# Optimization experiments

Hardware: AMD Instinct MI355X
Metric: run time of the kernel (lower is better)

Reference implementation:

```python
import math
import jax
import jax.numpy as jnp
from jax import lax


D_MODEL = 1024
BATCH = 4
SEQ = 4096
DEPTH = 4

GRID_W = 64
CTX_LEN = 256
QBLOCK = 128

DIFF_HEADS = 4
DIFF_QK_DIM = 64
DIFF_V_DIM = 2 * DIFF_QK_DIM
DIFF_WIDTH = DIFF_HEADS * DIFF_V_DIM

S5_WIDTH = 512
S5_GROUP = 16
S5_GROUPS = S5_WIDTH // S5_GROUP
S5_STATE = 64

WIN_Q_HEADS = 8
WIN_KV_HEADS = 2
WIN_HEAD_DIM = 64
WIN_GROUP = WIN_Q_HEADS // WIN_KV_HEADS
WIN_WIDTH = WIN_Q_HEADS * WIN_HEAD_DIM
WINDOW = 128

ROPE_DIM = 64
N_BRANCHES = 3
D_FF = 4 * D_MODEL
ROPE_BASE = 10000.0
EPS = 1e-6
NEG_INF = -1e30

IN_WIDTHS = (2 * DIFF_HEADS * DIFF_QK_DIM, 2 * DIFF_HEADS * DIFF_QK_DIM, DIFF_WIDTH, S5_WIDTH,
             WIN_WIDTH, WIN_KV_HEADS * WIN_HEAD_DIM, WIN_KV_HEADS * WIN_HEAD_DIM, N_BRANCHES * D_MODEL)
D_IN = sum(IN_WIDTHS)


def _in_offsets():
    offs, acc = [], 0
    for w in IN_WIDTHS[:-1]:
        acc += w
        offs.append(acc)
    return offs


def rms_norm(x, g):
    xf = x.astype(jnp.float32)
    y = xf * lax.rsqrt(jnp.mean(jnp.square(xf), -1, keepdims=True) + EPS)
    return (y * g.astype(jnp.float32)).astype(x.dtype)


def axial_rope(rows, head_dim):
    n_freq = head_dim // 4
    inv = ROPE_BASE ** (-jnp.arange(n_freq, dtype=jnp.float32) / n_freq)
    r = jnp.repeat(jnp.arange(rows, dtype=jnp.float32), GRID_W)
    col = jnp.tile(jnp.arange(GRID_W, dtype=jnp.float32), rows)
    ang = jnp.concatenate([r[:, None] * inv, col[:, None] * inv], -1)
    return jnp.cos(ang), jnp.sin(ang)


def apply_rope(x, cos, sin):
    bshape = (1, x.shape[1]) + (1,) * (x.ndim - 3) + (cos.shape[-1],)
    cos = cos.reshape(bshape)
    sin = sin.reshape(bshape)
    x1, x2 = jnp.split(x.astype(jnp.float32), 2, -1)
    return jnp.concatenate([x1 * cos - x2 * sin, x2 * cos + x1 * sin], -1).astype(x.dtype)


def diff_attention(q_lat, k_lat, v_lat, q_ctx, k_ctx, v_ctx, cos, sin, q_g, k_g, lam, lam_init, out_g, need_ctx):
    b, n, _ = q_lat.shape
    nc = q_ctx.shape[1]
    sh = (2, DIFF_HEADS, DIFF_QK_DIM)
    scale = DIFF_QK_DIM ** -0.5
    ql = apply_rope(rms_norm(q_lat.reshape((b, n) + sh), q_g), cos, sin)
    kl = apply_rope(rms_norm(k_lat.reshape((b, n) + sh), k_g), cos, sin)
    kc = rms_norm(k_ctx.reshape((b, nc) + sh), k_g)
    vl = v_lat.reshape(b, n, DIFF_HEADS, DIFF_V_DIM)
    vc = v_ctx.reshape(b, nc, DIFF_HEADS, DIFF_V_DIM)
    k_all = jnp.concatenate([kc, kl], 1)
    v_all = jnp.concatenate([vc, vl], 1)

    def attend(q, k, v):
        s = jnp.einsum('bqmhd,bkmhd->bmhqk', q, k).astype(jnp.float32) * scale
        p = jax.nn.softmax(s, -1)
        p = p[:, 0] - lam * p[:, 1]
        return jnp.einsum('bhqk,bkhe->bqhe', p.astype(v.dtype), v)

    def post(o, length):
        o = rms_norm(o, out_g) * (1.0 - lam_init)
        return o.reshape(b, length, DIFF_WIDTH)

    nb = n // QBLOCK
    q_blocks = ql.reshape((b, nb, QBLOCK) + sh).swapaxes(0, 1)
    o = lax.map(lambda qb: attend(qb, k_all, v_all), q_blocks)
    y_lat = post(o.swapaxes(0, 1).reshape(b, n, DIFF_HEADS, DIFF_V_DIM), n)
    y_ctx = None
    if need_ctx:
        qc = rms_norm(q_ctx.reshape((b, nc) + sh), q_g)
        y_ctx = post(attend(qc, kc, vc), nc)
    return y_lat, y_ctx


def window_gqa(q_lat, k_lat, v_lat, q_ctx, k_ctx, v_ctx, cos, sin, q_g, k_g, sink, need_ctx):
    b, n, _ = q_lat.shape
    nc = q_ctx.shape[1]
    scale = WIN_HEAD_DIM ** -0.5
    ql = apply_rope(rms_norm(q_lat.reshape(b, n, WIN_KV_HEADS, WIN_GROUP, WIN_HEAD_DIM), q_g), cos, sin)
    kl = apply_rope(rms_norm(k_lat.reshape(b, n, WIN_KV_HEADS, WIN_HEAD_DIM), k_g), cos, sin)
    vl = v_lat.reshape(b, n, WIN_KV_HEADS, WIN_HEAD_DIM)
    kc = rms_norm(k_ctx.reshape(b, nc, WIN_KV_HEADS, WIN_HEAD_DIM), k_g)
    vc = v_ctx.reshape(b, nc, WIN_KV_HEADS, WIN_HEAD_DIM)
    sink_l = sink.astype(jnp.float32).reshape(WIN_KV_HEADS, WIN_GROUP)

    nb = n // QBLOCK
    qb = ql.reshape(b, nb, QBLOCK, WIN_KV_HEADS, WIN_GROUP, WIN_HEAD_DIM)
    pad = ((0, 0), (QBLOCK, QBLOCK), (0, 0), (0, 0))
    kp = jnp.pad(kl, pad).reshape(b, nb + 2, QBLOCK, WIN_KV_HEADS, WIN_HEAD_DIM)
    vp = jnp.pad(vl, pad).reshape(b, nb + 2, QBLOCK, WIN_KV_HEADS, WIN_HEAD_DIM)
    k_band = jnp.concatenate([kp[:, :-2], kp[:, 1:-1], kp[:, 2:]], 2)
    v_band = jnp.concatenate([vp[:, :-2], vp[:, 1:-1], vp[:, 2:]], 2)
    qi = jnp.arange(QBLOCK)
    sj = jnp.arange(3 * QBLOCK)
    key_pos = jnp.arange(nb)[:, None] * QBLOCK - QBLOCK + sj[None, :]
    rel = sj[None, :] - QBLOCK - qi[:, None]
    valid = (jnp.abs(rel) <= WINDOW)[None] & ((key_pos >= 0) & (key_pos < n))[:, None, :]

    s_band = jnp.einsum('bnqkgd,bnskd->bnkgqs', qb, k_band).astype(jnp.float32) * scale
    s_band = jnp.where(valid[None, :, None, None], s_band, NEG_INF)
    s_ctx = jnp.einsum('bnqkgd,bskd->bnkgqs', qb, kc).astype(jnp.float32) * scale
    s_sink = jnp.broadcast_to(sink_l[None, None, :, :, None, None], s_ctx.shape[:-1] + (1,))
    p = jax.nn.softmax(jnp.concatenate([s_ctx, s_band, s_sink], -1), -1).astype(vl.dtype)
    o = (jnp.einsum('bnkgqs,bskd->bnqkgd', p[..., :nc], vc)
         + jnp.einsum('bnkgqs,bnskd->bnqkgd', p[..., nc:nc + 3 * QBLOCK], v_band))
    y_lat = o.reshape(b, n, WIN_WIDTH)
    y_ctx = None
    if need_ctx:
        qc = rms_norm(q_ctx.reshape(b, nc, WIN_KV_HEADS, WIN_GROUP, WIN_HEAD_DIM), q_g)
        s = jnp.einsum('bqkgd,bskd->bkgqs', qc, kc).astype(jnp.float32) * scale
        s_sk = jnp.broadcast_to(sink_l[None, :, :, None, None], s.shape[:-1] + (1,))
        pc = jax.nn.softmax(jnp.concatenate([s, s_sk], -1), -1).astype(vc.dtype)
        y_ctx = jnp.einsum('bkgqs,bskd->bqkgd', pc[..., :nc], vc).reshape(b, nc, WIN_WIDTH)
    return y_lat, y_ctx


def s5_discretize(lam_re, lam_im, log_dt, b_re, b_im):
    dt = jnp.exp(log_dt)[:, None]
    mag = jnp.exp(lam_re * dt)
    ang = lam_im * dt
    a_re = mag * jnp.cos(ang)
    a_im = mag * jnp.sin(ang)
    den = jnp.square(lam_re) + jnp.square(lam_im)
    n_re = a_re - 1.0
    f_re = (n_re * lam_re + a_im * lam_im) / den
    f_im = (a_im * lam_re - n_re * lam_im) / den
    bb_re = f_re[..., None] * b_re - f_im[..., None] * b_im
    bb_im = f_re[..., None] * b_im + f_im[..., None] * b_re
    return a_re, a_im, bb_re, bb_im


def _ssm_combine(left, right):
    a1r, a1i, b1r, b1i = left
    a2r, a2i, b2r, b2i = right
    return (a2r * a1r - a2i * a1i, a2r * a1i + a2i * a1r,
            a2r * b1r - a2i * b1i + b2r, a2r * b1i + a2i * b1r + b2i)


def s5_scan(a_re, a_im, bu_re, bu_im, reverse, init=None):
    if init is not None:
        idx = bu_re.shape[1] - 1 if reverse else 0
        s_re, s_im = init
        bu_re = bu_re.at[:, idx].add(a_re * s_re - a_im * s_im)
        bu_im = bu_im.at[:, idx].add(a_re * s_im + a_im * s_re)
    ar = jnp.broadcast_to(a_re, bu_re.shape)
    ai = jnp.broadcast_to(a_im, bu_re.shape)
    _, _, s_re, s_im = lax.associative_scan(_ssm_combine, (ar, ai, bu_re, bu_im), reverse=reverse, axis=1)
    return s_re, s_im


def s5_readout(c_re, c_im, s_re, s_im):
    y = jnp.einsum('ghp,blgp->blgh', c_re, s_re) - jnp.einsum('ghp,blgp->blgh', c_im, s_im)
    return y.reshape(y.shape[0], y.shape[1], S5_WIDTH)


def s5_mixer(u_lat, u_ctx, lam_re, lam_im, log_dt, b_re, b_im, c_re, c_im, d_skip, w_glu, need_ctx):
    f32 = jnp.float32
    b, n, _ = u_lat.shape
    nc = u_ctx.shape[1]
    ul = u_lat.astype(f32).reshape(b, n, S5_GROUPS, S5_GROUP)
    uc = u_ctx.astype(f32).reshape(b, nc, S5_GROUPS, S5_GROUP)
    dsk = d_skip.astype(f32)
    y_lat = u_lat.astype(f32) * dsk
    y_ctx = u_ctx.astype(f32) * dsk if need_ctx else None
    for direction, reverse in ((0, False), (1, True)):
        a_re, a_im, bb_re, bb_im = s5_discretize(lam_re[direction].astype(f32), lam_im[direction].astype(f32),
                                                 log_dt[direction].astype(f32), b_re[direction].astype(f32),
                                                 b_im[direction].astype(f32))
        cr = c_re[direction].astype(f32)
        ci = c_im[direction].astype(f32)
        cs_re, cs_im = s5_scan(a_re, a_im, jnp.einsum('gph,blgh->blgp', bb_re, uc),
                               jnp.einsum('gph,blgh->blgp', bb_im, uc), reverse)
        edge = 0 if reverse else nc - 1
        ls_re, ls_im = s5_scan(a_re, a_im, jnp.einsum('gph,blgh->blgp', bb_re, ul),
                               jnp.einsum('gph,blgh->blgp', bb_im, ul), reverse,
                               init=(cs_re[:, edge], cs_im[:, edge]))
        y_lat = y_lat + s5_readout(cr, ci, ls_re, ls_im)
        if need_ctx:
            y_ctx = y_ctx + s5_readout(cr, ci, cs_re, cs_im)

    def glu(y):
        g = jax.nn.gelu(y.astype(u_lat.dtype))
        return g * jax.nn.sigmoid(g @ w_glu)

    return glu(y_lat), (glu(y_ctx) if need_ctx else None)


def setup_inputs(seed: int = 0) -> dict:
    key = jax.random.key(seed)
    ks = iter(jax.random.split(key, 48))
    f32 = jnp.float32

    def nrm(shape, scale):
        return jax.random.normal(next(ks), shape, f32) * scale

    def gain(shape):
        return 1.0 + nrm(shape, 0.02)

    L, D = DEPTH, D_MODEL
    G, P, HG = S5_GROUPS, S5_STATE, S5_GROUP
    n_idx = jnp.arange(P, dtype=f32)
    return {
        'x': nrm((BATCH, SEQ, D), 1.0),
        'c': nrm((BATCH, D), 1.0),
        'ctx': nrm((BATCH, CTX_LEN, D), 1.0),
        'c_ctx': nrm((D,), 1.0),
        'w_mod': nrm((L, D, 6 * D), 0.5 * D ** -0.5),
        'b_mod': nrm((L, 6 * D), 0.02),
        'norm1_g': gain((L, D)),
        'norm2_g': gain((L, D)),
        'w_in': nrm((L, D, D_IN), D ** -0.5),
        'diff_q_norm_g': gain((L, DIFF_QK_DIM)),
# ... rest of the reference not shown
```

## Files before the change

### kernel.hip

```cpp
#include <hip/hip_runtime.h>
#include <hip/hip_cooperative_groups.h>
#include <cstdio>
#include <cstdint>
namespace cg = cooperative_groups;

typedef unsigned short bf16_t;
typedef short bf16x8 __attribute__((ext_vector_type(8)));
typedef short bf16x4 __attribute__((ext_vector_type(4)));
typedef float f32x4 __attribute__((ext_vector_type(4)));
typedef float f32x2 __attribute__((ext_vector_type(2)));
typedef unsigned u32x4 __attribute__((ext_vector_type(4)));
typedef unsigned u32x2 __attribute__((ext_vector_type(2)));
typedef __bf16 bf2_t __attribute__((ext_vector_type(2)));

#define DI __device__ __forceinline__
#define MFMA16(a, b, c) __builtin_amdgcn_mfma_f32_16x16x32_bf16((a), (b), (c), 0, 0, 0)

constexpr int D = 1024, NB = 4, SEQ = 4096, DEPTH = 4, CTX = 256, POS = CTX + SEQ  ;
constexpr int NLAT = NB * SEQ  , NCTX = NB * CTX  , NTOK = NLAT + NCTX  ;
constexpr int DIN = 5888, DFF = 4096;
constexpr float EPS = 1e-6f;
constexpr float LOG2E = 1.4426950408889634f;
constexpr int NCH = POS / 32;

// ... 28 lines not shown
constexpr size_t OFF_EB = OFF_GB + (size_t)NTOK * 512 * 2;
constexpr size_t OFF_END = OFF_EB + (size_t)NB * 32 * 2 * (NCH + 8) * 64 * 8;
constexpr size_t OFF_BAR = OFF_END;
constexpr size_t BAR_BYTES = 16384;
constexpr size_t WS_NEED = OFF_BAR + BAR_BYTES;
constexpr size_t OFF_M = OFF_QD;
constexpr size_t OFF_U = OFF_R1;
static_assert((size_t)NTOK * DFF * 2 <= OFF_END - OFF_R1, "u alias");

struct Params {
  const float *x, *c, *ctx, *c_ctx, *w_mod, *b_mod, *norm1_g, *norm2_g, *w_in;
  const float *dq_g, *dk_g, *lq1, *lk1, *lq2, *lk2, *dout_g;
  const float *s5_lre, *s5_lim, *s5_ldt, *s5_bre, *s5_bim, *s5_cre, *s5_cim, *s5_d, *s5_wglu;
  const float *wq_g, *wk_g, *w_sink;
  const float *w_pd, *w_ps, *w_pw, *w_out, *w_ff1, *w_ff2;
  float* out;
  unsigned char* ws;
};

DI int get_tid() { int t = threadIdx.x; asm volatile("" : "+v"(t)); return t; }
DI int get_bid() { int b = blockIdx.x; asm volatile("" : "+s"(b)); return b; }
DI unsigned pack2(float lo, float hi) { f32x2 v = {lo, hi}; bf2_t r = __builtin_convertvector(v, bf2_t); return __builtin_bit_cast(unsigned, r); }
DI float sigmoidf_(float x) { return 1.0f / (1.0f + __expf(-x)); }
DI float gelu_tanh(float x) { const float z = 0.7978845608028654f * (x + 0.044715f * x * x * x); const float e = __expf(2.0f * z); const float t = 1.0f - 2.0f / (e + 1.0f); return 0.5f * x * (1.0f + t); }
DI f32x4 ld_bf4(const bf16_t* p_) { const u32x2 r = *(const u32x2*)p_; f32x4 v; v[0] = __uint_as_float(r[0] << 16); v[1] = __uint_as_float(r[0] & 0xffff0000u); v[2] = __uint_as_float(r[1] << 16); v[3] = __uint_as_float(r[1] & 0xffff0000u); return v; }
DI float xshfl(float v, int m) { return __shfl_xor(v, m, 64); }

constexpr int SMEM_BYTES = 65552;
constexpr int LDT = 72;

DI u32x4 gload_async(const void* ptr) { u32x4 r; asm volatile("global_load_dwordx4 %0, %1, off" : "=v"(r) : "v"(ptr) : "memory"); return r; }
#define VM_WAIT8(N, R, Q) asm volatile("s_waitcnt vmcnt(" #N ")" : "+v"(R[0]), "+v"(R[1]), "+v"(R[2]), "+v"(R[3]), "+v"(Q[0]), "+v"(Q[1]), "+v"(Q[2]), "+v"(Q[3]) :: "memory")
DI void gemm_mainloop(f32x4 (&acc)[4][4], const bf16_t* __restrict__ A, int lda, const bf16_t* __restrict__ B, int ldb, int K, bf16_t* As, bf16_t* Bs) {
  const int tid = get_tid(), lane = tid & 63, wid = tid >> 6, wr = wid >> 1, wc = wid & 1, lr = lane & 15, lg = lane >> 4;
  const int crow = tid >> 3, ckc = (tid & 7) * 8;
  constexpr int TB = 128 * 64;
  const int swc = (((tid & 7) ^ (crow & 7)) * 8);
  u32x4 ra0[4], rb0[4], ra1[4], rb1[4];
  const bf16_t* Ap = A + (size_t)crow * lda + ckc; const bf16_t* Bp = B + (size_t)crow * ldb + ckc;
#define GM_LOAD(RA, RB, KOFF) do { _Pragma("unroll") for (int i = 0; i < 4; ++i) { RA[i] = gload_async(Ap + (size_t)(i * 32) * lda + (KOFF)); RB[i] = gload_async(Bp + (size_t)(i * 32) * ldb + (KOFF)); } } while (0)
#define GM_STORE(RA, RB, BUF) do { _Pragma("unroll") for (int i = 0; i < 4; ++i) { *(u32x4*)(As + (BUF) * 2 * TB + (crow + i * 32) * 64 + swc) = RA[i]; *(u32x4*)(As + (BUF) * 2 * TB + TB + (crow + i * 32) * 64 + swc) = RB[i]; } } while (0)
#define GM_COMPUTE(BUF) do { const bf16_t* as_ = As + (BUF) * 2 * TB; const bf16_t* bs_ = as_ + TB; \
    _Pragma("unroll") for (int ks = 0; ks < 2; ++ks) { bf16x8 af[4], bfr[4]; const int co_ = ((ks * 4 + lg) ^ (lr & 7)) * 8; \
      _Pragma("unroll") for (int mi = 0; mi < 4; ++mi) af[mi] = *(const bf16x8*)(as_ + (wr * 64 + mi * 16 + lr) * 64 + co_); \
      _Pragma("unroll") for (int ni = 0; ni < 4; ++ni) bfr[ni] = *(const bf16x8*)(bs_ + (wc * 64 + ni * 16 + lr) * 64 + co_); \
      _Pragma("unroll") for (int mi = 0; mi < 4; ++mi) _Pragma("unroll") for (int ni = 0; ni < 4; ++ni) acc[mi][ni] = MFMA16(bfr[ni], af[mi], acc[mi][ni]); } } while (0)
  asm volatile("s_waitcnt vmcnt(0)" ::: "memory");
  GM_LOAD(ra0, rb0, 0); GM_LOAD(ra1, rb1, 64);
  __syncthreads();
  VM_WAIT8(8, ra0, rb0); GM_STORE(ra0, rb0, 0); GM_LOAD(ra0, rb0, (128 < K ? 128 : 0));
  __syncthreads();
  for (int k0 = 0; k0 < K; k0 += 128) {
    const int kn1 = k0 + 192 < K ? k0 + 192 : 0, kn0 = k0 + 256 < K ? k0 + 256 : 0;
    VM_WAIT8(8, ra1, rb1); GM_STORE(ra1, rb1, 1); GM_LOAD(ra1, rb1, kn1);
    GM_COMPUTE(0); __syncthreads();
    VM_WAIT8(8, ra0, rb0); GM_STORE(ra0, rb0, 0); GM_LOAD(ra0, rb0, kn0);
    GM_COMPUTE(1); __syncthreads();
  }
  VM_WAIT8(0, ra0, rb0); VM_WAIT8(0, ra1, rb1);
#undef GM_LOAD
#undef GM_STORE
#undef GM_COMPUTE
}
DI void zero_acc(f32x4 (&acc)[4][4]) {
#pragma unroll
  for (int mi = 0; mi < 4; ++mi)
#pragma unroll
    for (int ni = 0; ni < 4; ++ni) acc[mi][ni] = (f32x4){0.f, 0.f, 0.f, 0.f};
}

DI void convert_tile(const float* __restrict__ src, int K, int N, bf16_t* __restrict__ dst, int kt, int nt, float* tile) {
  const int tid = get_tid();
  { const int r = tid >> 4, c4 = (tid & 15) * 4;
#pragma unroll
    for (int i = 0; i < 4; ++i) { const int k = r + i * 16; const f32x4 v = *(const f32x4*)(src + (size_t)(kt * 64 + k) * N + nt * 64 + c4);
      tile[k * 65 + c4 + 0] = v[0]; tile[k * 65 + c4 + 1] = v[1]; tile[k * 65 + c4 + 2] = v[2]; tile[k * 65 + c4 + 3] = v[3]; } }
  __syncthreads();
  { const int n = tid >> 2, kc = (tid & 3) * 16; u32x4 o0, o1;
#pragma unroll
    for (int q = 0; q < 4; ++q) { o0[q] = pack2(tile[(kc + 2 * q) * 65 + n], tile[(kc + 2 * q + 1) * 65 + n]); o1[q] = pack2(tile[(kc + 8 + 2 * q) * 65 + n], tile[(kc + 8 + 2 * q + 1) * 65 + n]); }
    bf16_t* d = dst + (size_t)(nt * 64 + n) * K + kt * 64 + kc; *(u32x4*)d = o0; *(u32x4*)(d + 8) = o1; }
  __syncthreads();
}
DI void convert_layer(const Params& p, int l, unsigned char* smem) {
  float* tile = (float*)smem;
  unsigned char* ws = p.ws;
  for (int t = get_bid(); t < 4224; t += gridDim.x) {
    const float* src; bf16_t* dst; int K, N, idx;
    if (t < 1472) { idx = t; src = p.w_in + (size_t)l * D * DIN; K = D; N = DIN; dst = (bf16_t*)(ws + OFF_W_IN); }
    else if (t < 1536) { idx = t - 1472; src = p.s5_wglu + (size_t)l * 512 * 512; K = 512; N = 512; dst = (bf16_t*)(ws + OFF_W_GLU); }
    else if (t < 1664) { idx = t - 1536; src = p.w_pd + (size_t)l * 512 * D; K = 512; N = D; dst = (bf16_t*)(ws + OFF_W_PD); }
    else if (t < 1792) { idx = t - 1664; src = p.w_ps + (size_t)l * 512 * D; K = 512; N = D; dst = (bf16_t*)(ws + OFF_W_PS); }
    else if (t < 1920) { idx = t - 1792; src = p.w_pw + (size_t)l * 512 * D; K = 512; N = D; dst = (bf16_t*)(ws + OFF_W_PW); }
    else if (t < 2176) { idx = t - 1920; src = p.w_out + (size_t)l * D * D; K = D; N = D; dst = (bf16_t*)(ws + OFF_W_OUT); }
    else if (t < 3200) { idx = t - 2176; src = p.w_ff1 + (size_t)l * D * DFF; K = D; N = DFF; dst = (bf16_t*)(ws + OFF_W_FF1); }
    else { idx = t - 3200; src = p.w_ff2 + (size_t)l * DFF * D; K = DFF; N = D; dst = (bf16_t*)(ws + OFF_W_FF2); }
    const int nts = N / 64; convert_tile(src, K, N, dst, idx / nts, idx % nts, tile);
  }
}

DI void phase0_misc(const Params& p, unsigned char* smem) {
  unsigned char* ws = p.ws;
  const int tid = get_tid();
  { f32x4* h4 = (f32x4*)(ws + OFF_H); const f32x4* x4 = (const f32x4*)p.x; const f32x4* c4 = (const f32x4*)p.ctx;
    const size_t nx = (size_t)NLAT * D / 4, nc = (size_t)NCTX * D / 4;
    for (size_t i = (size_t)get_bid() * 256 + tid; i < nx + nc; i += (size_t)gridDim.x * 256) h4[i] = i < nx ? x4[i] : c4[i - nx]; }
  if (get_bid() == 0) {
    float* rope = (float*)(ws + OFF_ROPE);
    for (int i = tid; i < 1024; i += 256) { const int pos = i >> 4, f = i & 15; const float inv = powf(10000.0f, -(float)f / 16.0f); const float ang = (float)pos * inv; rope[i] = cosf(ang); rope[1024 + i] = sinf(ang); }
    if (tid < DEPTH) { const int l = tid; float s1 = 0.f, s2 = 0.f;
      for (int i = 0; i < 64; ++i) { s1 += p.lq1[l * 64 + i] * p.lk1[l * 64 + i]; s2 += p.lq2[l * 64 + i] * p.lk2[l * 64 + i]; }
      const float lam_init = 0.8f - 0.6f * expf(-0.3f * (float)l);
      ((float*)(ws + OFF_LAM))[l] = expf(s1) - expf(s2) + lam_init; }
    if (tid >= 64 && tid < 64 + DEPTH) { const int l = tid - 64; float a = 0.f, b2 = 0.f, c2 = 0.f, d2 = 0.f;
      for (int i = 0; i < 64; ++i) { a = fmaxf(a, fabsf(p.dq_g[l * 64 + i])); b2 = fmaxf(b2, fabsf(p.dk_g[l * 64 + i])); c2 = fmaxf(c2, fabsf(p.wq_g[l * 64 + i])); d2 = fmaxf(d2, fabsf(p.wk_g[l * 64 + i])); }
      ((float*)(ws + OFF_LAM))[4 + l] = 8.0f * LOG2E * 1.02f * a * b2;
      ((float*)(ws + OFF_LAM))[8 + l] = 8.0f * LOG2E * 1.02f * c2 * d2;
      for (int i = 0; i < 8; ++i) ((unsigned*)(ws + OFF_LAM))[16 + l * 8 + i] = 0u; }
  }
  float* sc = (float*)smem;
  float* red = sc + 5 * 1024;
  for (int i = tid; i < 5 * 1024; i += 256) { const int bb = i >> 10, k = i & 1023; const float v = bb < 4 ? p.c[bb * 1024 + k] : p.c_ctx[k]; sc[i] = v / (1.0f + __expf(-v)); }
  __syncthreads();
  float* modv = (float*)(ws + OFF_MODV);
  for (int t = get_bid(); t < DEPTH * 96; t += gridDim.x) {
    const int l = t / 96, cb = t % 96, kq = tid >> 6, cl = tid & 63, col = cb * 64 + cl;
    const float* w = p.w_mod + (size_t)l * D * 6144 + col;
    float s[5] = {0.f, 0.f, 0.f, 0.f, 0.f};
    for (int k = kq * 256; k < kq * 256 + 256; ++k) { const float wv = w[(size_t)k * 6144];
#pragma unroll
      for (int bb = 0; bb < 5; ++bb) s[bb] += sc[bb * 1024 + k] * wv; }
#pragma unroll
    for (int bb = 0; bb < 5; ++bb) red[(kq * 5 + bb) * 64 + cl] = s[bb];
    __syncthreads();
    for (int i = tid; i < 5 * 64; i += 256) { const int bb = i >> 6, c2 = i & 63; const float v = red[(0 * 5 + bb) * 64 + c2] + red[(1 * 5 + bb) * 64 + c2] + red[(2 * 5 + bb) * 64 + c2] + red[(3 * 5 + bb) * 64 + c2];
      modv[((size_t)l * 5 + bb) * 6144 + cb * 64 + c2] = v + p.b_mod[l * 6144 + cb * 64 + c2]; }
    __syncthreads();
  }
}

DI void norm_phase(const Params& p, int l, const float* gvec, int sh_off, int sc_off, int nrows) {
  const int tid = get_tid(), lane = tid & 63, wid = tid >> 6;
  const float* h = (const float*)(p.ws + OFF_H); bf16_t* out = (bf16_t*)(p.ws + OFF_ABUF);
  const float* modv = (const float*)(p.ws + OFF_MODV) + (size_t)l * 5 * 6144;
  for (int t = get_bid(); t < nrows / 4; t += gridDim.x) {
    const int row = t * 4 + wid; const int bb = row < NLAT ? row / SEQ : 4;
    const float* hr = h + (size_t)row * D; const float* mv = modv + bb * 6144;
    f32x4 v[4]; float ss = 0.f;
#pragma unroll
    for (int it = 0; it < 4; ++it) { v[it] = *(const f32x4*)(hr + it * 256 + lane * 4); ss += v[it][0] * v[it][0] + v[it][1] * v[it][1] + v[it][2] * v[it][2] + v[it][3] * v[it][3]; }
#pragma unroll
    for (int m = 1; m < 64; m <<= 1) ss += xshfl(ss, m);
    const float rstd = rsqrtf(ss * (1.0f / 1024.0f) + EPS);
#pragma unroll
    for (int it = 0; it < 4; ++it) { const int idx = it * 256 + lane * 4;
      const f32x4 g = *(const f32x4*)(gvec + idx), s1 = *(const f32x4*)(mv + sc_off + idx), s0 = *(const f32x4*)(mv + sh_off + idx);
      float y[4];
#pragma unroll
      for (int j = 0; j < 4; ++j) y[j] = v[it][j] * rstd * g[j] * (1.0f + s1[j]) + s0[j];
      u32x2 o; o[0] = pack2(y[0], y[1]); o[1] = pack2(y[2], y[3]); *(u32x2*)(out + (size_t)row * D + idx) = o; }
  }
}

DI void inproj_epilogue(const Params& p, int l, const f32x4 (&acc)[4][4], int m0, int n0) {
  unsigned char* ws = p.ws;
  const int tid = get_tid(), lane = tid & 63, wid = tid >> 6, wr = wid >> 1, wc = wid & 1, lr = lane & 15, lg = lane >> 4;
  const bool is_lat = m0 < NLAT;
  int b, i0; if (is_lat) { b = m0 / SEQ; i0 = m0 % SEQ; } else { const int c0 = m0 - NLAT; b = c0 / CTX; i0 = c0 % CTX; }
  const int pos0 = is_lat ? CTX + i0 : i0;
  const int hc = n0 + wc * 64;
  int seg;
  if (n0 < 512) seg = 0; else if (n0 < 1024) seg = 1; else if (n0 < 1536) seg = 2; else if (n0 < 2048) seg = 3; else if (n0 < 2560) seg = 4; else if (n0 < 2688) seg = 5; else if (n0 < 2816) seg = 6; else seg = 7;
  if (seg == 0 || seg == 1 || seg == 4 || seg == 5) {
    const float* gv; bf16_t* dst; float qs = 1.0f;
    if (seg == 0) { const int c = hc; gv = p.dq_g + l * 64; dst = (bf16_t*)(ws + OFF_QD) + ((size_t)((b * 2 + c / 256) * 4 + (c % 256) / 64) * POS) * 64; qs = 0.125f * LOG2E; }
    else if (seg == 1) { const int c = hc - 512; gv = p.dk_g + l * 64; dst = (bf16_t*)(ws + OFF_KD) + ((size_t)((b * 2 + c / 256) * 4 + (c % 256) / 64) * POS) * 64; }
    else if (seg == 4) { const int c = hc - 2048; gv = p.wq_g + l * 64; dst = (bf16_t*)(ws + OFF_QW) + ((size_t)(b * 8 + c / 64) * POS) * 64; qs = 0.125f * LOG2E; }
    else { const int c = hc - 2560; gv = p.wk_g + l * 64; dst = (bf16_t*)(ws + OFF_KW) + ((size_t)(b * 2 + c / 64) * POS) * 64; }
    const float* rope = (const float*)(ws + OFF_ROPE);
    f32x4 gq[4];
#pragma unroll
    for (int ni = 0; ni < 4; ++ni) gq[ni] = *(const f32x4*)(gv + ni * 16 + lg * 4);
#pragma unroll
    for (int mi = 0; mi < 4; ++mi) {
      const int r = wr * 64 + mi * 16 + lr;
      float ss = 0.f;
#pragma unroll
      for (int ni = 0; ni < 4; ++ni)
#pragma unroll
        for (int j = 0; j < 4; ++j) ss += acc[mi][ni][j] * acc[mi][ni][j];
      ss += xshfl(ss, 16); ss += xshfl(ss, 32);
      const float rstd = rsqrtf(ss * (1.0f / 64.0f) + EPS);
      f32x4 v[4];
#pragma unroll
      for (int ni = 0; ni < 4; ++ni) v[ni] = acc[mi][ni] * rstd * gq[ni];
      if (is_lat) {
        const int li = i0 + r, gr = li >> 6, gc = li & 63;
#pragma unroll
        for (int ni = 0; ni < 2; ++ni) {
          const int pi = ni == 0 ? gr : gc;
          const f32x4 cs = *(const f32x4*)(rope + pi * 16 + lg * 4), sn = *(const f32x4*)(rope + 1024 + pi * 16 + lg * 4);
          const f32x4 x1 = v[ni], x2 = v[ni + 2];
          v[ni] = x1 * cs - x2 * sn; v[ni + 2] = x2 * cs + x1 * sn;
        }
      }
      bf16_t* drow = dst + (size_t)(pos0 + r) * 64 + lg * 4;
#pragma unroll
      for (int ni = 0; ni < 4; ++ni) { u32x2 o; o[0] = pack2(v[ni][0] * qs, v[ni][1] * qs); o[1] = pack2(v[ni][2] * qs, v[ni][3] * qs); *(u32x2*)(drow + ni * 16) = o; }
    }
  } else if (seg == 2 || seg == 6) {
#pragma unroll
    for (int mi = 0; mi < 4; ++mi) {
      const int pos = pos0 + wr * 64 + mi * 16 + lr;
#pragma unroll
      for (int ni = 0; ni < 4; ++ni)
#pragma unroll
        for (int j = 0; j < 4; ++j) {
          const int col = hc + ni * 16 + lg * 4 + j; bf16_t* dst;
          if (seg == 2) { const int c = col - 1024; dst = (bf16_t*)(ws + OFF_VDT) + ((size_t)(b * 4 + c / 128) * 128 + (c % 128)) * POS + pos; }
          else { const int c = col - 2688; dst = (bf16_t*)(ws + OFF_VWT) + ((size_t)(b * 2 + c / 64) * 64 + (c % 64)) * POS + pos; }
          *dst = (bf16_t)(pack2(acc[mi][ni][j], 0.f) & 0xffffu);
        }
    }
  } else if (seg == 3) {
    bf16_t* su = (bf16_t*)(ws + OFF_SU);
#pragma unroll
    for (int mi = 0; mi < 4; ++mi) { const int pos = pos0 + wr * 64 + mi * 16 + lr;
#pragma unroll
      for (int ni = 0; ni < 4; ++ni) { u32x2 o; o[0] = pack2(acc[mi][ni][0], acc[mi][ni][1]); o[1] = pack2(acc[mi][ni][2], acc[mi][ni][3]);
        *(u32x2*)(su + ((size_t)(b * 32 + (hc - 1536) / 16 + ni) * POS + pos) * 16 + lg * 4) = o; } }
// ... 380 lines not shown
      u32x2 o; o[0] = pack2(y[0], y[1]); o[1] = pack2(y[2], y[3]); *(u32x2*)(gb + (size_t)row * 512 + g * 16 + lg * 4) = o; }
  }
}

DI void mixer_phase(const Params& p, int l, unsigned char* smem) {
  const bool need_ctx = l < DEPTH - 1;
  volatile int* smw = (volatile int*)(smem + SMEM_BYTES - 16);
  constexpr int QL = SEQ / QU, QC = CTX / QU, QLD = SEQ / QUD, QCD = CTX / QUD;
  const int n_s5 = 16, n_dl = 2 * QLD, n_dc = need_ctx ? 2 * QCD : 0, n_wl = 4 * QL, n_wc = need_ctx ? 4 * QC : 0;
  const int total = n_dl + n_s5 + n_dc + n_wl + n_wc;
  const int x0 = get_bid() & 7;
  for (int dx = 0; dx < 8; ++dx) {
    const int xq = (x0 + dx) & 7;
    unsigned* ctr = (unsigned*)(p.ws + OFF_LAM) + 16 + l * 8 + xq;
    for (;;) {
      __syncthreads();
      if (get_tid() == 0) *smw = (int)atomicAdd(ctr, 1u);
      __syncthreads();
      int u = *smw;
      u = __builtin_amdgcn_readfirstlane(u);
      if (u >= total) break;
      int type, bq, hd, qi; bool is_lat = true;
      if (u < n_s5) { const int idx = xq * 16 + u; type = 1; bq = idx >> 5; hd = idx & 31; qi = 0; }
      else if ((u -= n_s5) < n_dl) { const int gidx = xq + 8 * (u / QLD); type = 0; bq = gidx >> 2; hd = gidx & 3; qi = u % QLD; }
      else if ((u -= n_dl) < n_dc) { const int gidx = xq + 8 * (u / QCD); type = 0; is_lat = false; bq = gidx >> 2; hd = gidx & 3; qi = u % QCD; }
      else if ((u -= n_dc) < n_wl) { type = 2; bq = xq >> 1; hd = (xq & 1) * 4 + (u & 3); qi = u >> 2; }
      else { u -= n_wl; type = 2; is_lat = false; bq = xq >> 1; hd = (xq & 1) * 4 + (u & 3); qi = u >> 2; }
      if (type == 0) diff_unit(p, l, bq, hd, is_lat, qi, smem);
      else if (type == 1) s5_unit(p, l, bq, hd, smem);
      else win_unit(p, l, bq, hd, is_lat, qi, smem);
    }
  }
}

#define EPI_LOOP_BEGIN { const int tid_ = get_tid(), lane_ = tid_ & 63, wid_ = tid_ >> 6, wr_ = wid_ >> 1, wc_ = wid_ & 1, lr_ = lane_ & 15, lg_ = lane_ >> 4; \
  _Pragma("unroll") for (int mi = 0; mi < 4; ++mi) { const int row = m0 + wr_ * 64 + mi * 16 + lr_; \
  _Pragma("unroll") for (int ni = 0; ni < 4; ++ni) { const int col = n0 + wc_ * 64 + ni * 16 + lg_ * 4;
#define EPI_LOOP_END } } }

DI void glu_phase(const Params& p, int MT, unsigned char* smem) {
  bf16_t* As = (bf16_t*)smem; bf16_t* Bs = As + 128 * LDT;
  const bf16_t* G = (const bf16_t*)(p.ws + OFF_GB); const bf16_t* W = (const bf16_t*)(p.ws + OFF_W_GLU); bf16_t* ys = (bf16_t*)(p.ws + OFF_YS);
  constexpr int NT = 4;
  for (int t = get_bid(); t < MT * NT; t += gridDim.x) {
    const int m0 = (t / NT) * 128, n0 = (t % NT) * 128;
    f32x4 acc[4][4]; zero_acc(acc);
    gemm_mainloop(acc, G + (size_t)m0 * 512, 512, W + (size_t)n0 * 512, 512, 512, As, Bs);
    EPI_LOOP_BEGIN
      const u32x2 gr = *(const u32x2*)(G + (size_t)row * 512 + col);
      const float g0 = __uint_as_float(gr[0] << 16), g1 = __uint_as_float(gr[0] & 0xffff0000u), g2 = __uint_as_float(gr[1] << 16), g3 = __uint_as_float(gr[1] & 0xffff0000u);
      u32x2 o; o[0] = pack2(g0 * sigmoidf_(acc[mi][ni][0]), g1 * sigmoidf_(acc[mi][ni][1])); o[1] = pack2(g2 * sigmoidf_(acc[mi][ni][2]), g3 * sigmoidf_(acc[mi][ni][3]));
      *(u32x2*)(ys + (size_t)row * 512 + col) = o;
    EPI_LOOP_END
  }
}
DI void merge_phase(const Params& p, int MT, unsigned char* smem) {
  bf16_t* As = (bf16_t*)smem; bf16_t* Bs = As + 128 * LDT;
  const bf16_t* gt = (const bf16_t*)(p.ws + OFF_GATES); bf16_t* mo = (bf16_t*)(p.ws + OFF_M);
  constexpr int NT = 8;
  for (int t = get_bid(); t < MT * NT; t += gridDim.x) {
    const int m0 = (t / NT) * 128, n0 = (t % NT) * 128;
    f32x4 acc[4][4]; zero_acc(acc);
#pragma unroll 1
    for (int br = 0; br < 3; ++br) {
      const bf16_t* Y = (const bf16_t*)(p.ws + (br == 0 ? OFF_YD : br == 1 ? OFF_YS : OFF_YW));
      const bf16_t* W = (const bf16_t*)(p.ws + (br == 0 ? OFF_W_PD : br == 1 ? OFF_W_PS : OFF_W_PW));
      gemm_mainloop(acc, Y + (size_t)m0 * 512, 512, W + (size_t)n0 * 512, 512, 512, As, Bs);
      if (br < 2) {
        EPI_LOOP_BEGIN
          const f32x4 g0 = ld_bf4(gt + (size_t)row * 3072 + br * 1024 + col), g1 = ld_bf4(gt + (size_t)row * 3072 + (br + 1) * 1024 + col);
#pragma unroll
          for (int j = 0; j < 4; ++j) acc[mi][ni][j] *= fmaxf(g0[j], 1e-30f) / fmaxf(g1[j], 1e-30f);
        EPI_LOOP_END
      } else {
        EPI_LOOP_BEGIN
          const f32x4 g2 = ld_bf4(gt + (size_t)row * 3072 + 2048 + col);
          u32x2 o; o[0] = pack2(acc[mi][ni][0] * fmaxf(g2[0], 1e-30f), acc[mi][ni][1] * fmaxf(g2[1], 1e-30f)); o[1] = pack2(acc[mi][ni][2] * fmaxf(g2[2], 1e-30f), acc[mi][ni][3] * fmaxf(g2[3], 1e-30f));
          *(u32x2*)(mo + (size_t)row * D + col) = o;
        EPI_LOOP_END
      }
    }
  }
}
DI void resid_phase(const Params& p, int l, const bf16_t* A, int K, const bf16_t* W, int gate_off, float* dst, int MT, unsigned char* smem) {
  bf16_t* As = (bf16_t*)smem; bf16_t* Bs = As + 128 * LDT;
  const float* h = (const float*)(p.ws + OFF_H);
  const float* modv = (const float*)(p.ws + OFF_MODV) + (size_t)l * 5 * 6144;
  constexpr int NT = 8;
  for (int t = get_bid(); t < MT * NT; t += gridDim.x) {
    const int m0 = (t / NT) * 128, n0 = (t % NT) * 128;
    f32x4 acc[4][4]; zero_acc(acc);
    gemm_mainloop(acc, A + (size_t)m0 * K, K, W + (size_t)n0 * K, K, K, As, Bs);
    const int bb = m0 < NLAT ? m0 / SEQ : 4;
    EPI_LOOP_BEGIN
      const f32x4 gv = *(const f32x4*)(modv + bb * 6144 + gate_off + col);
      const f32x4 hv = *(const f32x4*)(h + (size_t)row * D + col);
      *(f32x4*)(dst + (size_t)row * D + col) = hv + gv * acc[mi][ni];
    EPI_LOOP_END
  }
}
DI void ff1_phase(const Params& p, int MT, unsigned char* smem) {
  bf16_t* As = (bf16_t*)smem; bf16_t* Bs = As + 128 * LDT;
  const bf16_t* A = (const bf16_t*)(p.ws + OFF_ABUF); const bf16_t* W = (const bf16_t*)(p.ws + OFF_W_FF1); bf16_t* uo = (bf16_t*)(p.ws + OFF_U);
  constexpr int NT = DFF / 128;
  for (int t = get_bid(); t < MT * NT; t += gridDim.x) {
    const int m0 = (t / NT) * 128, n0 = (t % NT) * 128;
    f32x4 acc[4][4]; zero_acc(acc);
    gemm_mainloop(acc, A + (size_t)m0 * D, D, W + (size_t)n0 * D, D, D, As, Bs);
    EPI_LOOP_BEGIN
      float r[4];
#pragma unroll
      for (int j = 0; j < 4; ++j) { const float v = fmaxf(acc[mi][ni][j], 0.f); r[j] = v * v; }
      u32x2 o; o[0] = pack2(r[0], r[1]); o[1] = pack2(r[2], r[3]); *(u32x2*)(uo + (size_t)row * DFF + col) = o;
    EPI_LOOP_END
  }
}

#define XB_TMO      128
#define XB_XCNT(j)  (256  + 64 * (j))
#define XB_XSUB(j)  (1280 + 64 * (j))
#define XB_XGEN(j)  (2304 + 64 * (j))
#define XB_TOP      3328
#define XB_TOPGEN   3392
#define XCD_BAR_WORDS 3456
#define XB_SPIN_CAP (1u << 18)
#define XLAS __attribute__((address_space(3)))

__device__ __forceinline__ unsigned xb_ld(unsigned* p)              { return __hip_atomic_load(p, __ATOMIC_RELAXED, __HIP_MEMORY_SCOPE_AGENT); }
__device__ __forceinline__ unsigned xb_add(unsigned* p, unsigned v) { return __hip_atomic_fetch_add(p, v, __ATOMIC_RELAXED, __HIP_MEMORY_SCOPE_AGENT); }
__device__ __forceinline__ unsigned xb_xcc_id() { return (unsigned)__builtin_amdgcn_s_getreg((3 << 11) | 20) & 0xFu; }
#define XB_SPIN(cond, bar) do { unsigned _sp = 0; while (cond) { __builtin_amdgcn_s_sleep(1); \
    if ((++_sp & 255u) == 0u) { if (xb_ld(&(bar)[XB_TMO])) break; if (_sp > XB_SPIN_CAP) { atomicAdd(&(bar)[XB_TMO], 1u); break; } } } } while (0)

struct XcdBarrier {
    unsigned* bar; unsigned x;
    volatile XLAS unsigned* st;
};

__device__ __forceinline__ XcdBarrier xcd_barrier_post(unsigned* bar, volatile XLAS unsigned* st) {
    XcdBarrier b; b.bar = bar; b.x = xb_xcc_id(); b.st = st;
    if (threadIdx.x == 0) (void)xb_add(&bar[XB_XCNT(b.x)], 1u);
    return b;
}
__device__ __forceinline__ void xcd_barrier_complete(unsigned* bar, unsigned x, unsigned& nloc, unsigned& nx) {
    const unsigned G = gridDim.x * gridDim.y * gridDim.z;
    unsigned sum, cnt, mine, sp = 0u;
    for (;;) {
        sum = 0u; cnt = 0u; mine = 0u;
#pragma unroll
        for (unsigned j = 0; j < 16; ++j) { const unsigned c = xb_ld(&bar[XB_XCNT(j)]); sum += c; cnt += (c > 0u) ? 1u : 0u; mine = (j == x) ? c : mine; }
        if (sum == G) break;
        __builtin_amdgcn_s_sleep(1);
        if ((++sp & 255u) == 0u) { if (xb_ld(&bar[XB_TMO])) break; if (sp > XB_SPIN_CAP) { atomicAdd(&bar[XB_TMO], 1u); break; } }
    }
    nloc = mine > 0u ? mine : 1u; nx = cnt > 0u ? cnt : 1u;
}

__device__ __forceinline__ void xcd_barrier(const XcdBarrier& b) {
    asm volatile("s_waitcnt vmcnt(0)" ::: "memory");
    __syncthreads();
    if (threadIdx.x == 0) {
        unsigned* bar = b.bar;
        __builtin_amdgcn_s_waitcnt(0);
        unsigned nloc = b.st[0], nx = b.st[1];
        if (nloc == 0u) { xcd_barrier_complete(bar, b.x, nloc, nx); b.st[0] = nloc; b.st[1] = nx; }
        const unsigned old = xb_add(&bar[XB_XSUB(b.x)], 1u);
        const unsigned gen = old / nloc;
        if (old + 1u == (gen + 1u) * nloc) {
            __builtin_amdgcn_fence(__ATOMIC_RELEASE, "agent");
            asm volatile("s_waitcnt vmcnt(0)" ::: "memory");
            const unsigned og = xb_add(&bar[XB_TOP], 1u);
            const unsigned tg = og / nx;
            if (og + 1u == (tg + 1u) * nx) xb_add(&bar[XB_TOPGEN], 1u);
            else XB_SPIN(xb_ld(&bar[XB_TOPGEN]) == tg, bar);
            __builtin_amdgcn_fence(__ATOMIC_ACQUIRE, "agent");
            xb_add(&bar[XB_XGEN(b.x)], 1u);
            asm volatile("s_waitcnt vmcnt(0)" ::: "memory");
        } else {
            XB_SPIN(xb_ld(&bar[XB_XGEN(b.x)]) == gen, bar);
            __builtin_amdgcn_fence(__ATOMIC_ACQUIRE, "agent");
            asm volatile("s_waitcnt vmcnt(0)" ::: "memory");
        }
    }
    __syncthreads();
}


__global__ void __launch_bounds__(256, 2) fwd_megakernel(Params p) {
  __shared__ __attribute__((aligned(16))) unsigned char smem[SMEM_BYTES];
  __shared__ uint4 xb_words;
  cg::grid_group grid = cg::this_grid();
  unsigned char* ws = p.ws;
  if (threadIdx.x == 0) xb_words = make_uint4(0u, 0u, 0u, 0u);
  __syncthreads();
  const XcdBarrier xb = xcd_barrier_post((unsigned*)(ws + OFF_BAR), (volatile XLAS unsigned*)&xb_words);
  phase0_misc(p, smem);
  __syncthreads();
  convert_layer(p, 0, smem);
  if (p.ws == nullptr) grid.sync();
  for (int l = 0; l < DEPTH; ++l) {
    const bool need_ctx = l < DEPTH - 1;
    const int MT = need_ctx ? NTOK / 128 : NLAT / 128;
    xcd_barrier(xb);
    if (l > 0) convert_layer(p, l, smem);
    norm_phase(p, l, p.norm1_g + l * D, 0, 1024, NTOK);
    xcd_barrier(xb);
    inproj_phase(p, l, smem);
    xcd_barrier(xb);
    mixer_phase(p, l, smem);
    xcd_barrier(xb);
    glu_phase(p, MT, smem);
    xcd_barrier(xb);
    merge_phase(p, MT, smem);
    xcd_barrier(xb);
    resid_phase(p, l, (const bf16_t*)(ws + OFF_M), D, (const bf16_t*)(ws + OFF_W_OUT), 2048, (float*)(ws + OFF_H), MT, smem);
    xcd_barrier(xb);
    norm_phase(p, l, p.norm2_g + l * D, 3072, 4096, MT * 128);
    xcd_barrier(xb);
    ff1_phase(p, MT, smem);
    xcd_barrier(xb);
    resid_phase(p, l, (const bf16_t*)(ws + OFF_U), DFF, (const bf16_t*)(ws + OFF_W_FF2), 5120, need_ctx ? (float*)(ws + OFF_H) : p.out, MT, smem);
  }
}

extern "C" void kernel_launch(void* const* d_in, const int* in_sizes, int n_in, void* d_out, int out_size, void* d_ws, size_t ws_size, hipStream_t stream) {
  static int grid_blocks = 0;
  if (!grid_blocks) {
    int dev = 0, cus = 0, per_cu = 0;
    (void)hipGetDevice(&dev);
    (void)hipDeviceGetAttribute(&cus, hipDeviceAttributeMultiprocessorCount, dev);
    (void)hipOccupancyMaxActiveBlocksPerMultiprocessor(&per_cu, fwd_megakernel, 256, 0);
    if (per_cu > 2) per_cu = 2;
    if (per_cu < 1) per_cu = 1;
    grid_blocks = cus * per_cu;
  }
  if (ws_size < WS_NEED) { fprintf(stderr, "workspace too small: %zu < %zu\n", ws_size, (size_t)WS_NEED); return; }
  (void)hipMemsetAsync((unsigned char*)d_ws + OFF_BAR, 0, BAR_BYTES, stream);
  Params p{};
  const float* const* in = (const float* const*)d_in;
  p.x = in[0]; p.c = in[1]; p.ctx = in[2]; p.c_ctx = in[3]; p.w_mod = in[4]; p.b_mod = in[5]; p.norm1_g = in[6]; p.norm2_g = in[7]; p.w_in = in[8];
  p.dq_g = in[9]; p.dk_g = in[10]; p.lq1 = in[11]; p.lk1 = in[12]; p.lq2 = in[13]; p.lk2 = in[14]; p.dout_g = in[15];
  p.s5_lre = in[16]; p.s5_lim = in[17]; p.s5_ldt = in[18]; p.s5_bre = in[19]; p.s5_bim = in[20]; p.s5_cre = in[21]; p.s5_cim = in[22]; p.s5_d = in[23]; p.s5_wglu = in[24];
  p.wq_g = in[25]; p.wk_g = in[26]; p.w_sink = in[27];
  p.w_pd = in[28]; p.w_ps = in[29]; p.w_pw = in[30]; p.w_out = in[31]; p.w_ff1 = in[32]; p.w_ff2 = in[33];
  p.out = (float*)d_out; p.ws = (unsigned char*)d_ws;
  void* args[] = {&p};
  hipError_t e = hipLaunchCooperativeKernel((void*)fwd_megakernel, dim3(grid_blocks), dim3(256), args, 0, stream);
  if (e != hipSuccess) fprintf(stderr, "cooperative launch failed: %s (grid %d)\n", hipGetErrorString(e), grid_blocks);
}
```

Measured before the change: 6.977 ms.

## Overlap next-layer weight conversion with FF2 tail via work stealing; drop h init copy

After the FF2 residual phase, blocks that finish early grab next-layer weight conversion tiles (all except FF2 weights, which are still in use) through an atomic counter, so the conversion overlaps the tail of the phase instead of running after a barrier. Only the FF2-weight tiles are still converted after the layer barrier. The initial copy of x/ctx into the residual buffer is removed, and layer 0 reads x/ctx directly in the first norm and the first residual epilogue. This adds an atomic per tile and extra syncthreads, and relies on the per-layer counter being zeroed in phase0.

```diff
diff --git a/kernel.hip b/kernel.hip
--- a/kernel.hip
+++ b/kernel.hip
@@ -134,29 +134,41 @@
     bf16_t* d = dst + (size_t)(nt * 64 + n) * K + kt * 64 + kc; *(u32x4*)d = o0; *(u32x4*)(d + 8) = o1; }
   __syncthreads();
 }
-DI void convert_layer(const Params& p, int l, unsigned char* smem) {
+DI void convert_item(const Params& p, int l, int t, float* tile) {
+  unsigned char* ws = p.ws;
+  const float* src; bf16_t* dst; int K, N, idx;
+  if (t < 1472) { idx = t; src = p.w_in + (size_t)l * D * DIN; K = D; N = DIN; dst = (bf16_t*)(ws + OFF_W_IN); }
+  else if (t < 1536) { idx = t - 1472; src = p.s5_wglu + (size_t)l * 512 * 512; K = 512; N = 512; dst = (bf16_t*)(ws + OFF_W_GLU); }
+  else if (t < 1664) { idx = t - 1536; src = p.w_pd + (size_t)l * 512 * D; K = 512; N = D; dst = (bf16_t*)(ws + OFF_W_PD); }
+  else if (t < 1792) { idx = t - 1664; src = p.w_ps + (size_t)l * 512 * D; K = 512; N = D; dst = (bf16_t*)(ws + OFF_W_PS); }
+  else if (t < 1920) { idx = t - 1792; src = p.w_pw + (size_t)l * 512 * D; K = 512; N = D; dst = (bf16_t*)(ws + OFF_W_PW); }
+  else if (t < 2176) { idx = t - 1920; src = p.w_out + (size_t)l * D * D; K = D; N = D; dst = (bf16_t*)(ws + OFF_W_OUT); }
+  else if (t < 3200) { idx = t - 2176; src = p.w_ff1 + (size_t)l * D * DFF; K = D; N = DFF; dst = (bf16_t*)(ws + OFF_W_FF1); }
+  else { idx = t - 3200; src = p.w_ff2 + (size_t)l * DFF * D; K = DFF; N = D; dst = (bf16_t*)(ws + OFF_W_FF2); }
+  const int nts = N / 64; convert_tile(src, K, N, dst, idx / nts, idx % nts, tile);
+}
+constexpr int CONV_EARLY = 3200, CONV_ALL = 4224;
+DI void convert_layer(const Params& p, int l, int t_begin, unsigned char* smem) {
   float* tile = (float*)smem;
-  unsigned char* ws = p.ws;
-  for (int t = get_bid(); t < 4224; t += gridDim.x) {
-    const float* src; bf16_t* dst; int K, N, idx;
-    if (t < 1472) { idx = t; src = p.w_in + (size_t)l * D * DIN; K = D; N = DIN; dst = (bf16_t*)(ws + OFF_W_IN); }
-    else if (t < 1536) { idx = t - 1472; src = p.s5_wglu + (size_t)l * 512 * 512; K = 512; N = 512; dst = (bf16_t*)(ws + OFF_W_GLU); }
-    else if (t < 1664) { idx = t - 1536; src = p.w_pd + (size_t)l * 512 * D; K = 512; N = D; dst = (bf16_t*)(ws + OFF_W_PD); }
-    else if (t < 1792) { idx = t - 1664; src = p.w_ps + (size_t)l * 512 * D; K = 512; N = D; dst = (bf16_t*)(ws + OFF_W_PS); }
-    else if (t < 1920) { idx = t - 1792; src = p.w_pw + (size_t)l * 512 * D; K = 512; N = D; dst = (bf16_t*)(ws + OFF_W_PW); }
-    else if (t < 2176) { idx = t - 1920; src = p.w_out + (size_t)l * D * D; K = D; N = D; dst = (bf16_t*)(ws + OFF_W_OUT); }
-    else if (t < 3200) { idx = t - 2176; src = p.w_ff1 + (size_t)l * D * DFF; K = D; N = DFF; dst = (bf16_t*)(ws + OFF_W_FF1); }
-    else { idx = t - 3200; src = p.w_ff2 + (size_t)l * DFF * D; K = DFF; N = D; dst = (bf16_t*)(ws + OFF_W_FF2); }
-    const int nts = N / 64; convert_tile(src, K, N, dst, idx / nts, idx % nts, tile);
+  for (int t = t_begin + get_bid(); t < CONV_ALL; t += gridDim.x) convert_item(p, l, t, tile);
+}
+DI void convert_steal(const Params& p, int l, unsigned char* smem) {
+  float* tile = (float*)smem;
+  volatile int* smw = (volatile int*)(smem + SMEM_BYTES - 16);
+  unsigned* ctr = (unsigned*)(p.ws + OFF_LAM) + 48 + l;
+  for (;;) {
+    __syncthreads();
+    if (get_tid() == 0) *smw = (int)atomicAdd(ctr, 1u);
+    __syncthreads();
+    int t = *smw; t = __builtin_amdgcn_readfirstlane(t);
+    if (t >= CONV_EARLY) break;
+    convert_item(p, l, t, tile);
   }
 }
 
 DI void phase0_misc(const Params& p, unsigned char* smem) {
   unsigned char* ws = p.ws;
   const int tid = get_tid();
-  { f32x4* h4 = (f32x4*)(ws + OFF_H); const f32x4* x4 = (const f32x4*)p.x; const f32x4* c4 = (const f32x4*)p.ctx;
-    const size_t nx = (size_t)NLAT * D / 4, nc = (size_t)NCTX * D / 4;
-    for (size_t i = (size_t)get_bid() * 256 + tid; i < nx + nc; i += (size_t)gridDim.x * 256) h4[i] = i < nx ? x4[i] : c4[i - nx]; }
   if (get_bid() == 0) {
     float* rope = (float*)(ws + OFF_ROPE);
     for (int i = tid; i < 1024; i += 256) { const int pos = i >> 4, f = i & 15; const float inv = powf(10000.0f, -(float)f / 16.0f); const float ang = (float)pos * inv; rope[i] = cosf(ang); rope[1024 + i] = sinf(ang); }
@@ -168,7 +180,8 @@
       for (int i = 0; i < 64; ++i) { a = fmaxf(a, fabsf(p.dq_g[l * 64 + i])); b2 = fmaxf(b2, fabsf(p.dk_g[l * 64 + i])); c2 = fmaxf(c2, fabsf(p.wq_g[l * 64 + i])); d2 = fmaxf(d2, fabsf(p.wk_g[l * 64 + i])); }
       ((float*)(ws + OFF_LAM))[4 + l] = 8.0f * LOG2E * 1.02f * a * b2;
       ((float*)(ws + OFF_LAM))[8 + l] = 8.0f * LOG2E * 1.02f * c2 * d2;
-      for (int i = 0; i < 8; ++i) ((unsigned*)(ws + OFF_LAM))[16 + l * 8 + i] = 0u; }
+      for (int i = 0; i < 8; ++i) ((unsigned*)(ws + OFF_LAM))[16 + l * 8 + i] = 0u;
+      ((unsigned*)(ws + OFF_LAM))[48 + l] = 0u; }
   }
   float* sc = (float*)smem;
   float* red = sc + 5 * 1024;
@@ -191,13 +204,13 @@
   }
 }
 
-DI void norm_phase(const Params& p, int l, const float* gvec, int sh_off, int sc_off, int nrows) {
+DI void norm_phase(const Params& p, int l, const float* gvec, int sh_off, int sc_off, int nrows, bool first = false) {
   const int tid = get_tid(), lane = tid & 63, wid = tid >> 6;
   const float* h = (const float*)(p.ws + OFF_H); bf16_t* out = (bf16_t*)(p.ws + OFF_ABUF);
   const float* modv = (const float*)(p.ws + OFF_MODV) + (size_t)l * 5 * 6144;
   for (int t = get_bid(); t < nrows / 4; t += gridDim.x) {
     const int row = t * 4 + wid; const int bb = row < NLAT ? row / SEQ : 4;
-    const float* hr = h + (size_t)row * D; const float* mv = modv + bb * 6144;
+    const float* hr = first ? (row < NLAT ? p.x + (size_t)row * D : p.ctx + (size_t)(row - NLAT) * D) : h + (size_t)row * D; const float* mv = modv + bb * 6144;
     f32x4 v[4]; float ss = 0.f;
 #pragma unroll
     for (int it = 0; it < 4; ++it) { v[it] = *(const f32x4*)(hr + it * 256 + lane * 4); ss += v[it][0] * v[it][0] + v[it][1] * v[it][1] + v[it][2] * v[it][2] + v[it][3] * v[it][3]; }
@@ -744,7 +757,7 @@
     }
   }
 }
-DI void resid_phase(const Params& p, int l, const bf16_t* A, int K, const bf16_t* W, int gate_off, float* dst, int MT, unsigned char* smem) {
+DI void resid_phase(const Params& p, int l, const bf16_t* A, int K, const bf16_t* W, int gate_off, float* dst, int MT, unsigned char* smem, bool first = false) {
   bf16_t* As = (bf16_t*)smem; bf16_t* Bs = As + 128 * LDT;
   const float* h = (const float*)(p.ws + OFF_H);
   const float* modv = (const float*)(p.ws + OFF_MODV) + (size_t)l * 5 * 6144;
@@ -756,7 +769,7 @@
     const int bb = m0 < NLAT ? m0 / SEQ : 4;
     EPI_LOOP_BEGIN
       const f32x4 gv = *(const f32x4*)(modv + bb * 6144 + gate_off + col);
-      const f32x4 hv = *(const f32x4*)(h + (size_t)row * D + col);
+      const f32x4 hv = *(const f32x4*)((first ? (row < NLAT ? p.x + (size_t)row * D : p.ctx + (size_t)(row - NLAT) * D) : h + (size_t)row * D) + col);
       *(f32x4*)(dst + (size_t)row * D + col) = hv + gv * acc[mi][ni];
     EPI_LOOP_END
   }
@@ -858,14 +871,14 @@
   const XcdBarrier xb = xcd_barrier_post((unsigned*)(ws + OFF_BAR), (volatile XLAS unsigned*)&xb_words);
   phase0_misc(p, smem);
   __syncthreads();
-  convert_layer(p, 0, smem);
+  convert_layer(p, 0, 0, smem);
   if (p.ws == nullptr) grid.sync();
   for (int l = 0; l < DEPTH; ++l) {
     const bool need_ctx = l < DEPTH - 1;
     const int MT = need_ctx ? NTOK / 128 : NLAT / 128;
     xcd_barrier(xb);
-    if (l > 0) convert_layer(p, l, smem);
-    norm_phase(p, l, p.norm1_g + l * D, 0, 1024, NTOK);
+    if (l > 0) convert_layer(p, l, CONV_EARLY, smem);
+    norm_phase(p, l, p.norm1_g + l * D, 0, 1024, NTOK, l == 0);
     xcd_barrier(xb);
     inproj_phase(p, l, smem);
     xcd_barrier(xb);
@@ -875,13 +888,14 @@
     xcd_barrier(xb);
     merge_phase(p, MT, smem);
     xcd_barrier(xb);
-    resid_phase(p, l, (const bf16_t*)(ws + OFF_M), D, (const bf16_t*)(ws + OFF_W_OUT), 2048, (float*)(ws + OFF_H), MT, smem);
+    resid_phase(p, l, (const bf16_t*)(ws + OFF_M), D, (const bf16_t*)(ws + OFF_W_OUT), 2048, (float*)(ws + OFF_H), MT, smem, l == 0);
     xcd_barrier(xb);
     norm_phase(p, l, p.norm2_g + l * D, 3072, 4096, MT * 128);
     xcd_barrier(xb);
     ff1_phase(p, MT, smem);
     xcd_barrier(xb);
     resid_phase(p, l, (const bf16_t*)(ws + OFF_U), DFF, (const bf16_t*)(ws + OFF_W_FF2), 5120, need_ctx ? (float*)(ws + OFF_H) : p.out, MT, smem);
+    if (need_ctx) convert_steal(p, l + 1, smem);
   }
 }
 
```

After: 6.905 ms. No clear change (-1.0%).
